# Kernel optimization log

Hardware: AMD Instinct MI355X
Metric: run time of the kernel (lower is better)

Reference implementation:

```python
"""Two-layer hybrid streaming-encoder trunk (chunk-causal, CHUNK = 64 frames).

Layer 0 (even): one combined input projection feeds two parallel head groups:
  A: chunked softmax attention, every frame attends its own chunk and the 8 previous
     chunks (a gathered 9-chunk key band), plus a per-head learned bias indexed by
     clipped relative distance;
  B: S5-style diagonal complex state-space layer (32 groups of 16 channels, one
     64-dim complex diagonal state per group, ZOH discretisation, associative scan),
     output Re(C x) + D u, then GELU and a sigmoid GLU.
  Outputs are concatenated and mapped by one output projection.
Layer 1 (odd): stick-breaking attention (16 heads, no softmax, no positional code,
  strictly causal), swept over 128-query blocks, then one output projection.
Every layer: post-norm DeepNorm residual x <- LN(alpha*x + f(x)) around the mixer and
around a dense SwiGLU FFN.

Input  x: (BATCH, SEQ, D_MODEL) float32.  Output: (BATCH, SEQ, D_MODEL).
"""
import math
import jax, jax.numpy as jnp
from jax import lax

D_MODEL = 1024
BATCH = 4
SEQ = 8192
DEPTH = 2

CHUNK = 64
LEFT_CHUNKS = 8
BAND_CHUNKS = LEFT_CHUNKS + 1
BAND_LEN = BAND_CHUNKS * CHUNK
HEAD_DIM = 64
MIX_A_WIDTH = D_MODEL // 2
MIX_B_WIDTH = D_MODEL - MIX_A_WIDTH
A_HEADS = MIX_A_WIDTH // HEAD_DIM
MAX_REL = 2 * CHUNK
SSM_GROUP = 16
SSM_GROUPS = MIX_B_WIDTH // SSM_GROUP
SSM_STATE = 64
DT_MIN = 1e-3
DT_MAX = 1e-1
C_WIDTH = D_MODEL
C_HEADS = C_WIDTH // HEAD_DIM
SB_BLOCK = 128
D_FF = -(-8 * D_MODEL // (3 * 256)) * 256
DEEPNORM_ALPHA = (2 * DEPTH) ** 0.25
DEEPNORM_BETA = (8 * DEPTH) ** -0.25
LN_EPS = 1e-5
N_EVEN = (DEPTH + 1) // 2
N_ODD = DEPTH // 2
EVEN_IN = 3 * MIX_A_WIDTH + MIX_B_WIDTH
ODD_IN = 3 * C_WIDTH


def layer_norm(x, g, b):
    xf = x.astype(jnp.float32)
    mu = jnp.mean(xf, axis=-1, keepdims=True)
    var = jnp.mean(jnp.square(xf - mu), axis=-1, keepdims=True)
    y = (xf - mu) * lax.rsqrt(var + LN_EPS) * g.astype(jnp.float32) + b.astype(jnp.float32)
    return y.astype(x.dtype)


def chunk_band_attention(q, k, v, rel_table):
    """q,k,v: (B, S, MIX_A_WIDTH); rel_table: (A_HEADS, 2*MAX_REL+1)."""
    b_, s_, _ = q.shape
    n_chunks = s_ // CHUNK

    def heads(t):
        return t.reshape(b_, n_chunks, CHUNK, A_HEADS, HEAD_DIM).transpose(0, 3, 1, 2, 4)

    band = jnp.arange(n_chunks)[:, None] + jnp.arange(BAND_CHUNKS)[None, :]
    valid = jnp.repeat(band >= LEFT_CHUNKS, CHUNK, axis=1)
    q_pos = LEFT_CHUNKS * CHUNK + jnp.arange(CHUNK)
    k_pos = jnp.arange(BAND_LEN)
    rel = jnp.clip(q_pos[:, None] - k_pos[None, :], -MAX_REL, MAX_REL) + MAX_REL
    bias = rel_table[:, rel].astype(jnp.float32)
    scale = HEAD_DIM ** -0.5
    pad = ((0, 0), (LEFT_CHUNKS, 0), (0, 0), (0, 0))

    def one_sequence(args):
        qh, kh, vh = args
        kb = jnp.pad(kh, pad)[:, band].reshape(A_HEADS, n_chunks, BAND_LEN, HEAD_DIM)
        vb = jnp.pad(vh, pad)[:, band].reshape(A_HEADS, n_chunks, BAND_LEN, HEAD_DIM)
        s = jnp.einsum('hcqd,hckd->hcqk', qh, kb).astype(jnp.float32) * scale + bias[:, None]
        s = jnp.where(valid[None, :, None, :], s, -1e30)
        p = jax.nn.softmax(s, axis=-1)
        return jnp.einsum('hcqk,hckd->hcqd', p.astype(vb.dtype), vb)

    o = lax.map(one_sequence, (heads(q), heads(k), heads(v)))
    return o.transpose(0, 2, 3, 1, 4).reshape(b_, s_, MIX_A_WIDTH)


def _complex_affine_combine(e1, e2):
    a1r, a1i, b1r, b1i = e1
    a2r, a2i, b2r, b2i = e2
    ar = a2r * a1r - a2i * a1i
    ai = a2r * a1i + a2i * a1r
    br = a2r * b1r - a2i * b1i + b2r
    bi = a2r * b1i + a2i * b1r + b2i
    return (ar, ai, br, bi)


def s5_mixer(u, lam_re, lam_im, b_re, b_im, c_re, c_im, d_skip, log_dt, glu_w, glu_b):
    """u: (B, S, MIX_B_WIDTH). lam_*: (G, P); b_*: (G, P, 16); c_*: (G, 16, P); d_skip: (G, 16); log_dt: (G,)."""
    b_, s_, _ = u.shape
    f32 = jnp.float32
    ug = u.reshape(b_, s_, SSM_GROUPS, SSM_GROUP).astype(f32)
    dt = jnp.exp(log_dt.astype(f32))[:, None]
    lr = lam_re.astype(f32)
    li = lam_im.astype(f32)
    mag = jnp.exp(lr * dt)
    ar = mag * jnp.cos(li * dt)
    ai = mag * jnp.sin(li * dt)
    den = lr * lr + li * li
    fr = ((ar - 1.0) * lr + ai * li) / den
    fi = (ai * lr - (ar - 1.0) * li) / den
    br_, bi_ = b_re.astype(f32), b_im.astype(f32)
    bbar_r = fr[..., None] * br_ - fi[..., None] * bi_
    bbar_i = fr[..., None] * bi_ + fi[..., None] * br_
    bu_r = jnp.einsum('bsgi,gpi->sbgp', ug, bbar_r)
    bu_i = jnp.einsum('bsgi,gpi->sbgp', ug, bbar_i)
    a_r = jnp.broadcast_to(ar[None, None], (s_, 1, SSM_GROUPS, SSM_STATE))
    a_i = jnp.broadcast_to(ai[None, None], (s_, 1, SSM_GROUPS, SSM_STATE))
    _, _, x_r, x_i = lax.associative_scan(_complex_affine_combine, (a_r, a_i, bu_r, bu_i), axis=0)
    y = (jnp.einsum('sbgp,gip->bsgi', x_r, c_re.astype(f32))
         - jnp.einsum('sbgp,gip->bsgi', x_i, c_im.astype(f32))
         + d_skip.astype(f32) * ug)
    y = jax.nn.gelu(y).reshape(b_, s_, MIX_B_WIDTH)
    y = y * jax.nn.sigmoid(y @ glu_w.astype(f32) + glu_b.astype(f32))
    return y.astype(u.dtype)


def stick_breaking_attention(q, k, v):
    """q,k,v: (B, S, C_WIDTH). A[t,s] = beta_ts * prod_{s<j<t}(1 - beta_tj), s < t."""
    b_, s_, _ = q.shape

    def heads(t):
        return t.reshape(b_, s_, C_HEADS, HEAD_DIM).transpose(0, 2, 1, 3)

    qh, kh, vh = heads(q), heads(k), heads(v)
    scale = HEAD_DIM ** -0.5
    outs = []
    for blk in range(s_ // SB_BLOCK):
        t0 = blk * SB_BLOCK
        end = t0 + SB_BLOCK
        qb = qh[:, :, t0:end]
        kp = kh[:, :, :end]
        vp = vh[:, :, :end]
        z = jnp.einsum('bhqd,bhkd->bhqk', qb, kp).astype(jnp.float32) * scale
        t_idx = t0 + jnp.arange(SB_BLOCK)
        s_idx = jnp.arange(end)
        strict = s_idx[None, :] < t_idx[:, None]
        log_keep = jnp.where(strict, jax.nn.log_sigmoid(-z), 0.0)
        rev = lax.cumsum(log_keep, axis=3, reverse=True)
        after = jnp.concatenate([rev[..., 1:], jnp.zeros_like(rev[..., :1])], axis=-1)
        w = jnp.where(strict, jnp.exp(jax.nn.log_sigmoid(z) + after), 0.0)
        outs.append(jnp.einsum('bhqk,bhkd->bhqd', w.astype(vp.dtype), vp))
    o = jnp.concatenate(outs, axis=2)
    return o.transpose(0, 2, 1, 3).reshape(b_, s_, C_WIDTH)


def swiglu(x, w1, w3, w2):
    return (jax.nn.silu(x @ w1) * (x @ w3)) @ w2


def setup_inputs(seed: int = 0) -> dict:
    key = jax.random.key(seed)
    ks = jax.random.split(key, 24)
    f32 = jnp.float32
    nrm = lambda k, shape, s: jax.random.normal(k, shape, f32) * s
    x = jax.random.normal(ks[0], (BATCH, SEQ, D_MODEL), f32)
    even_w_in = nrm(ks[1], (N_EVEN, D_MODEL, EVEN_IN), D_MODEL ** -0.5)
    even_rel_bias = nrm(ks[2], (N_EVEN, A_HEADS, 2 * MAX_REL + 1), 0.1)
    n_idx = jnp.arange(SSM_STATE, dtype=f32)
    ssm_lambda_re = -0.5 + nrm(ks[3], (N_EVEN, SSM_GROUPS, SSM_STATE), 0.01)
    ssm_lambda_im = jnp.broadcast_to(math.pi * n_idx, (N_EVEN, SSM_GROUPS, SSM_STATE)).astype(f32)
    b_scale = (2 * SSM_GROUP) ** -0.5
    ssm_b_re = nrm(ks[4], (N_EVEN, SSM_GROUPS, SSM_STATE, SSM_GROUP), b_scale)
    ssm_b_im = nrm(ks[5], (N_EVEN, SSM_GROUPS, SSM_STATE, SSM_GROUP), b_scale)
    c_scale = (2 * SSM_STATE) ** -0.5
    ssm_c_re = nrm(ks[6], (N_EVEN, SSM_GROUPS, SSM_GROUP, SSM_STATE), c_scale)
    ssm_c_im = nrm(ks[7], (N_EVEN, SSM_GROUPS, SSM_GROUP, SSM_STATE), c_scale)
    ssm_d = nrm(ks[8], (N_EVEN, SSM_GROUPS, SSM_GROUP), 1.0)
    ssm_log_dt = jax.random.uniform(ks[9], (N_EVEN, SSM_GROUPS), f32, math.log(DT_MIN), math.log(DT_MAX))
    ssm_glu_w = nrm(ks[10], (N_EVEN, MIX_B_WIDTH, MIX_B_WIDTH), MIX_B_WIDTH ** -0.5)
    ssm_glu_b = nrm(ks[11], (N_EVEN, MIX_B_WIDTH), 0.01)
    even_w_out = nrm(ks[12], (N_EVEN, D_MODEL, D_MODEL), DEEPNORM_BETA * D_MODEL ** -0.5)
    odd_w_in = nrm(ks[13], (N_ODD, D_MODEL, ODD_IN), D_MODEL ** -0.5)
    odd_w_out = nrm(ks[14], (N_ODD, C_WIDTH, D_MODEL), DEEPNORM_BETA * C_WIDTH ** -0.5)
    ffn_w1 = nrm(ks[15], (DEPTH, D_MODEL, D_FF), D_MODEL ** -0.5)
    ffn_w3 = nrm(ks[16], (DEPTH, D_MODEL, D_FF), D_MODEL ** -0.5)
    ffn_w2 = nrm(ks[17], (DEPTH, D_FF, D_MODEL), DEEPNORM_BETA * D_FF ** -0.5)
    ln_mix_g = 1.0 + nrm(ks[18], (DEPTH, D_MODEL), 0.01)
    ln_mix_b = nrm(ks[19], (DEPTH, D_MODEL), 0.01)
    ln_ffn_g = 1.0 + nrm(ks[20], (DEPTH, D_MODEL), 0.01)
    ln_ffn_b = nrm(ks[21], (DEPTH, D_MODEL), 0.01)
    return {"x": x, "even_w_in": even_w_in, "even_rel_bias": even_rel_bias,
            "ssm_lambda_re": ssm_lambda_re, "ssm_lambda_im": ssm_lambda_im,
            "ssm_b_re": ssm_b_re, "ssm_b_im": ssm_b_im, "ssm_c_re": ssm_c_re, "ssm_c_im": ssm_c_im,
            "ssm_d": ssm_d, "ssm_log_dt": ssm_log_dt, "ssm_glu_w": ssm_glu_w, "ssm_glu_b": ssm_glu_b,
            "even_w_out": even_w_out, "odd_w_in": odd_w_in, "odd_w_out": odd_w_out,
            "ffn_w1": ffn_w1, "ffn_w3": ffn_w3, "ffn_w2": ffn_w2,
            "ln_mix_g": ln_mix_g, "ln_mix_b": ln_mix_b, "ln_ffn_g": ln_ffn_g, "ln_ffn_b": ln_ffn_b}


def reference(x, even_w_in, even_rel_bias, ssm_lambda_re, ssm_lambda_im, ssm_b_re, ssm_b_im,
              ssm_c_re, ssm_c_im, ssm_d, ssm_log_dt, ssm_glu_w, ssm_glu_b, even_w_out,
              odd_w_in, odd_w_out, ffn_w1, ffn_w3, ffn_w2, ln_mix_g, ln_mix_b, ln_ffn_g, ln_ffn_b):
    h = x
    for layer in range(DEPTH):
        if layer % 2 == 0:
            e = layer // 2
            proj = h @ even_w_in[e]
            qa, ka, va, ub = jnp.split(proj, [MIX_A_WIDTH, 2 * MIX_A_WIDTH, 3 * MIX_A_WIDTH], axis=-1)
            oa = chunk_band_attention(qa, ka, va, even_rel_bias[e])
            ob = s5_mixer(ub, ssm_lambda_re[e], ssm_lambda_im[e], ssm_b_re[e], ssm_b_im[e],
                          ssm_c_re[e], ssm_c_im[e], ssm_d[e], ssm_log_dt[e], ssm_glu_w[e], ssm_glu_b[e])
            mix = jnp.concatenate([oa, ob], axis=-1) @ even_w_out[e]
        else:
            o = layer // 2
            qc, kc, vc = jnp.split(h @ odd_w_in[o], 3, axis=-1)
            mix = stick_breaking_attention(qc, kc, vc) @ odd_w_out[o]
        h = layer_norm(DEEPNORM_ALPHA * h + mix, ln_mix_g[layer], ln_mix_b[layer])
        ffn = swiglu(h, ffn_w1[layer], ffn_w3[layer], ffn_w2[layer])
        h = layer_norm(DEEPNORM_ALPHA * h + ffn, ln_ffn_g[layer], ln_ffn_b[layer])
    return h
```

## Files before the change

kernel.hip:

```cpp
#include <hip/hip_runtime.h>
#include <hip/hip_cooperative_groups.h>
#include <cstdio>
#include <cstdint>
namespace cg = cooperative_groups;
#ifndef REP_PRO
#define REP_PRO 1
#define REP_S5 1
#define REP_CA 1
#define REP_SB 1
#define REP_SYNC 1
#endif
namespace pg8 {
#define PG8_LAS __attribute__((address_space(3)))
typedef unsigned short bf16_t;
typedef short bf16x8 __attribute__((ext_vector_type(8)));
typedef float f32x4 __attribute__((ext_vector_type(4)));
typedef unsigned u32x4 __attribute__((ext_vector_type(4)));
constexpr int BM = 256, BK = 64, HALF = 128, HTB = HALF * BK * 2  , STAGE_BYTES = 8 * HTB, NXCD = 8, WGM = 8;

__host__ __device__ __forceinline__ int lds_byte(int r, int c) { const int st = (r >> 4) * 2 + (c >> 5), rr = r & 15, cc = c & 31, ob = rr * 64 + cc * 2; return st * 1024 + (ob ^ (((ob >> 9) & 1) << 5)); }
__host__ __device__ __forceinline__ void stage_rc(int b, int& R, int& C) { const int st = b / 1024, sb = b % 1024, swz = sb ^ (((sb >> 9) & 1) << 5); R = (st >> 1) * 16 + swz / 64; C = (st & 1) * 32 + (swz % 64) / 2; }
__host__ __device__ __forceinline__ int perm32(int rho) { const int n = rho >> 4, i = rho & 15; return 8 * (i >> 2) + 4 * n + (i & 3); }

struct Unit { int pm, pn; };
// ... 79 lines not shown
            PG8_LDB(B0, 0, 0); PG8_LDB(B1, 0, 1); PG8_SCHED; PG8_LDA(At, 0, 0); PG8_STAGE(PG8_SA(1, 1), a1 + hstep, voffA);
            PG8_WAIT_V(8); PG8_WAIT_L(0); PG8_BAR; PG8_MMA(0, 0, At, B0); PG8_MMA(0, 1, At, B1); PG8_BAR; PG8_SCHED;
            PG8_LDA(At, 0, 1); PG8_STAGE(PG8_SB(0, 0), b2, voffB); PG8_STAGE(PG8_SB(0, 1), b2 + hstep, voffB); PG8_STAGE(PG8_SA(0, 0), a2, voffA);
            PG8_WAIT_V(8); PG8_WAIT_L(0); PG8_BAR; PG8_MMA(1, 0, At, B0); PG8_MMA(1, 1, At, B1); PG8_BAR; PG8_SCHED;
            PG8_LDB(B0, 1, 0); PG8_LDB(B1, 1, 1); PG8_SCHED; PG8_LDA(At, 1, 0); PG8_STAGE(PG8_SA(0, 1), a2 + hstep, voffA);
            PG8_WAIT_V(8); PG8_WAIT_L(0); PG8_BAR; PG8_MMA(0, 0, At, B0); PG8_MMA(0, 1, At, B1); PG8_BAR; PG8_SCHED;
            PG8_LDA(At, 1, 1); PG8_STAGE(PG8_SB(1, 0), b3, voffB); PG8_STAGE(PG8_SB(1, 1), b3 + hstep, voffB); PG8_STAGE(PG8_SA(1, 0), a3, voffA);
            PG8_WAIT_V(8); PG8_WAIT_L(0); PG8_BAR; PG8_MMA(1, 0, At, B0); PG8_MMA(1, 1, At, B1); PG8_BAR; PG8_SCHED;
            } else {
            PG8_LDB(B0, 0, 0); PG8_SCHED; PG8_LDA(At, 0, 0); PG8_STAGE(PG8_SA(1, 1), a1 + hstep, voffA);
            PG8_WAIT_L(8); PG8_BAR; PG8_WAIT_L(0); PG8_MMA(0, 0, At, B0); PG8_BAR; PG8_SCHED;
            PG8_LDB(B1, 0, 1); PG8_STAGE(PG8_SB(0, 0), b2, voffB);
            PG8_BAR; PG8_WAIT_L(0); PG8_MMA(0, 1, At, B1); PG8_BAR;
            PG8_LDA(At, 0, 1); PG8_STAGE(PG8_SA(0, 0), a2, voffA);
            PG8_BAR; PG8_WAIT_L(0); PG8_MMA(1, 0, At, B0); PG8_BAR; PG8_SCHED;
            PG8_STAGE(PG8_SB(0, 1), b2 + hstep, voffB);
            PG8_WAIT_V(6); PG8_BAR; PG8_MMA(1, 1, At, B1); PG8_BAR;
            PG8_LDB(B0, 1, 0); PG8_SCHED; PG8_LDA(At, 1, 0); PG8_STAGE(PG8_SA(0, 1), a2 + hstep, voffA);
            PG8_WAIT_L(8); PG8_BAR; PG8_WAIT_L(0); PG8_MMA(0, 0, At, B0); PG8_BAR; PG8_SCHED;
            PG8_LDB(B1, 1, 1); PG8_STAGE(PG8_SB(1, 0), b3, voffB);
            PG8_BAR; PG8_WAIT_L(0); PG8_MMA(0, 1, At, B1); PG8_BAR;
            PG8_LDA(At, 1, 1); PG8_STAGE(PG8_SA(1, 0), a3, voffA);
            PG8_BAR; PG8_WAIT_L(0); PG8_MMA(1, 0, At, B0); PG8_BAR; PG8_SCHED;
            PG8_STAGE(PG8_SB(1, 1), b3 + hstep, voffB);
            PG8_WAIT_V(6); PG8_BAR; PG8_MMA(1, 1, At, B1); PG8_BAR;
            }
        }
        if constexpr (ALIGN_EPI) { if (wr == 0) PG8_BAR; }
        if constexpr (!Epi::AFTER_DRAIN) { E(acc, cur, wr, wc, fr, fq); S.done(cur); }
        if (!has_next) break;
#pragma unroll
        for (int a = 0; a < 2; ++a)
#pragma unroll
            for (int b = 0; b < 2; ++b)
#pragma unroll
                for (int m = 0; m < 4; ++m)
#pragma unroll
                    for (int n = 0; n < 2; ++n) acc[a][b][m][n] = (f32x4){0.f, 0.f, 0.f, 0.f};
        cur = nxt; cA = nA; cB = nB; ++ui;
        if constexpr (ALIGN_EPI) { if (wr == 1) PG8_BAR; }
    }
    PG8_WAIT_V(0);
    if constexpr (!ALIGN_EPI) { if (wr == 0) PG8_BAR; }
    PG8_BAR;
    if constexpr (Epi::AFTER_DRAIN) { E.fused(acc, cur, wr, wc, fr, fq, lds, wid, lane); S.done(cur); }
#undef PG8_SA
#undef PG8_SB
#undef PG8_STAGE
#undef PG8_LDA
#undef PG8_LDB
#undef PG8_MMA
#undef PG8_WAIT_V
#undef PG8_WAIT_L
#undef PG8_BAR
#undef PG8_SCHED
}
}

#define LAS __attribute__((address_space(3)))
typedef pg8::bf16_t bf16_t;
typedef pg8::bf16x8 bf16x8;
typedef pg8::f32x4 f32x4;
typedef pg8::u32x4 u32x4;
typedef float f32x16 __attribute__((ext_vector_type(16)));
typedef float f32x2 __attribute__((ext_vector_type(2)));
typedef unsigned u32x2 __attribute__((ext_vector_type(2)));

constexpr int NB = 4, SEQ = 8192, DM = 1024, MTOK = NB * SEQ;
constexpr int DFF = 2816;
constexpr int NGRP = 32, NST = 64, GCH = 16, NCHK = SEQ / 64;
constexpr float LOG2E = 1.4426950408889634f;
constexpr float QSCALE = 0.125f * LOG2E;
constexpr float ALPHA = 1.4142135623730951f;
constexpr float LN_EPS = 1e-5f;

constexpr size_t MiB = 1u << 20;
constexpr size_t WS_S5P = 1 * MiB, WS_S5S = 2 * MiB, WS_S5X = 10 * MiB;
constexpr size_t WS_WQKU0 = 18 * MiB, WS_WV0 = 21 * MiB, WS_WGLU = 22 * MiB, WS_WOUT0 = 23 * MiB, WS_W13_0 = 25 * MiB, WS_W2_0 = 36 * MiB;
constexpr size_t WS_WQK1 = 42 * MiB, WS_WV1 = 46 * MiB, WS_WOUT1 = 48 * MiB, WS_W13_1 = 50 * MiB, WS_W2_1 = 61 * MiB;
constexpr size_t WS_HB = 68 * MiB, WS_PROJ = 132 * MiB, WS_VT = 260 * MiB, WS_HID = 132 * MiB, WS_MIX = 324 * MiB, WS_YG = 388 * MiB, WS_END = 420 * MiB;
constexpr size_t S5P_ABAR = 0, S5P_AL = 16384, S5P_BBAR = 65536, S5P_CMAT = 65536 + 262144, S5P_BIAS = S5P_CMAT + 131072;
constexpr int BIAS_LD = 260;

constexpr int LDS_BYTES = 131072 + 1024;

__device__ __forceinline__ float bf2f(unsigned short h) { return __uint_as_float(((unsigned)h) << 16); }
__device__ __forceinline__ unsigned pk2(float lo, float hi) { return pg8::cvt_pk_bf16(lo, hi); }
__device__ __forceinline__ float fast_exp2(float x) { return __builtin_amdgcn_exp2f(x); }
__device__ __forceinline__ float fast_log2(float x) { return __builtin_amdgcn_logf(x); }
__device__ __forceinline__ float fast_rcp(float x) { return __builtin_amdgcn_rcpf(x); }
__device__ __forceinline__ float sigmoidf_(float v) { return fast_rcp(1.0f + fast_exp2(-v * LOG2E)); }

struct EpiStoreBf16 {
    static constexpr bool PERM = true, AFTER_DRAIN = false;
    bf16_t* O; int ldc; int scale_cols; float scale0;
    __device__ __forceinline__ void operator()(const f32x4 (&acc)[2][2][4][2], const pg8::Unit& u, int wr, int wc, int fr, int fq) const {
        const int row0 = u.pm * 256 + wr * 64 + fr, col0 = u.pn * 256 + wc * 32 + 8 * fq;
        const float sc = (u.pn * 256 < scale_cols) ? scale0 : 1.0f;
#pragma unroll
        for (int ai = 0; ai < 2; ++ai)
#pragma unroll
            for (int m = 0; m < 4; ++m) { bf16_t* rowp = O + (size_t)(row0 + ai * 128 + m * 16) * ldc + col0;
#pragma unroll
                for (int bj = 0; bj < 2; ++bj) { const f32x4 v0 = acc[ai][bj][m][0] * sc, v1 = acc[ai][bj][m][1] * sc; u32x4 w;
                    w.x = pk2(v0[0], v0[1]); w.y = pk2(v0[2], v0[3]); w.z = pk2(v1[0], v1[1]); w.w = pk2(v1[2], v1[3]);
                    *(u32x4*)(rowp + bj * 128) = w; } }
    }
};
struct EpiSwiglu {
    static constexpr bool PERM = true, AFTER_DRAIN = false;
    bf16_t* O; int ldc;
    __device__ __forceinline__ void operator()(const f32x4 (&acc)[2][2][4][2], const pg8::Unit& u, int wr, int wc, int fr, int fq) const {
        const int row0 = u.pm * 256 + wr * 64 + fr, col0 = u.pn * 128 + wc * 32 + 8 * fq;
#pragma unroll
        for (int ai = 0; ai < 2; ++ai)
#pragma unroll
            for (int m = 0; m < 4; ++m) { bf16_t* rowp = O + (size_t)(row0 + ai * 128 + m * 16) * ldc + col0; float h[8];
#pragma unroll
                for (int n = 0; n < 2; ++n)
#pragma unroll
                    for (int e = 0; e < 4; ++e) { const float a = acc[ai][0][m][n][e], b = acc[ai][1][m][n][e]; h[n * 4 + e] = a * sigmoidf_(a) * b; }
                u32x4 w; w.x = pk2(h[0], h[1]); w.y = pk2(h[2], h[3]); w.z = pk2(h[4], h[5]); w.w = pk2(h[6], h[7]);
                *(u32x4*)rowp = w; }
    }
};
struct EpiResF32 {
    static constexpr bool PERM = false, AFTER_DRAIN = false;
    const float* res; float* out; float alpha;
    __device__ __forceinline__ void operator()(const f32x4 (&acc)[2][2][4][2], const pg8::Unit& u, int wr, int wc, int fr, int fq) const {
        const int col0 = u.pn * 256 + wc * 32 + 4 * fq;
#pragma unroll
        for (int ai = 0; ai < 2; ++ai)
#pragma unroll
            for (int m = 0; m < 4; ++m) { const size_t off = (size_t)(u.pm * 256 + ai * 128 + wr * 64 + m * 16 + fr) * DM + col0;
#pragma unroll
                for (int bj = 0; bj < 2; ++bj)
#pragma unroll
                    for (int n = 0; n < 2; ++n) { const f32x4 rs = *(const f32x4*)(res + off + bj * 128 + n * 16); *(f32x4*)(out + off + bj * 128 + n * 16) = rs * alpha + acc[ai][bj][m][n]; } }
    }
};
struct EpiGlu {
    static constexpr bool PERM = true, AFTER_DRAIN = false;
    const bf16_t* YG; const float* bias; bf16_t* O;
    __device__ __forceinline__ void operator()(const f32x4 (&acc)[2][2][4][2], const pg8::Unit& u, int wr, int wc, int fr, int fq) const {
        const int row0 = u.pm * 256 + wr * 64 + fr, col0 = u.pn * 256 + wc * 32 + 8 * fq;
#pragma unroll
        for (int ai = 0; ai < 2; ++ai)
#pragma unroll
            for (int m = 0; m < 4; ++m) { const size_t row = (size_t)(row0 + ai * 128 + m * 16);
#pragma unroll
                for (int bj = 0; bj < 2; ++bj) { const int c = col0 + bj * 128;
                    const u32x4 y = *(const u32x4*)(YG + row * 512 + c); const f32x4 b0 = *(const f32x4*)(bias + c), b1 = *(const f32x4*)(bias + c + 4);
                    const f32x4 v0 = acc[ai][bj][m][0] + b0, v1 = acc[ai][bj][m][1] + b1; float o[8];
                    o[0] = bf2f(y.x & 0xffff) * sigmoidf_(v0[0]); o[1] = bf2f(y.x >> 16) * sigmoidf_(v0[1]); o[2] = bf2f(y.y & 0xffff) * sigmoidf_(v0[2]); o[3] = bf2f(y.y >> 16) * sigmoidf_(v0[3]);
                    o[4] = bf2f(y.z & 0xffff) * sigmoidf_(v1[0]); o[5] = bf2f(y.z >> 16) * sigmoidf_(v1[1]); o[6] = bf2f(y.w & 0xffff) * sigmoidf_(v1[2]); o[7] = bf2f(y.w >> 16) * sigmoidf_(v1[3]);
                    u32x4 w; w.x = pk2(o[0], o[1]); w.y = pk2(o[2], o[3]); w.z = pk2(o[4], o[5]); w.w = pk2(o[6], o[7]);
                    *(u32x4*)(O + row * DM + 512 + c) = w; } }
    }
};

__device__ __forceinline__ void transpose_item(const float* W, int ldw, int K, bf16_t* WT, int dst_row0, LAS float* scr, int k0, int n0, int lane) {
#pragma unroll 8
    for (int i = 0; i < 32; ++i) { const int kk = 2 * i + (lane >> 5); scr[kk * 33 + (lane & 31)] = W[(size_t)(k0 + kk) * ldw + n0 + (lane & 31)]; }
    asm volatile("s_waitcnt lgkmcnt(0)" ::: "memory");
    const int c = lane & 7;
#pragma unroll
    for (int j = 0; j < 4; ++j) { const int n = (lane >> 3) + 8 * j; const LAS float* s = scr + (8 * c) * 33 + n;
// ... 190 lines not shown
        S[(size_t)it * NST + I.lane] = (f32x2){xr, xi};
        asm volatile("s_waitcnt lgkmcnt(0)" ::: "memory");
    }
}
__device__ __forceinline__ void phase_s5b(const Ctx& C) {
    const Ids I = phase_ids();
    const f32x2* S = wsp<f32x2>(C, WS_S5S); f32x2* X = wsp<f32x2>(C, WS_S5X);
    for (int it = I.gw; it < NB * NGRP; it += I.ngw) {
        const int g = it % NGRP; const f32x2 AL = wsp<f32x2>(C, WS_S5P + S5P_AL)[g * NST + I.lane];
        float xr = 0.f, xi = 0.f; const size_t base = (size_t)it * NCHK * NST + I.lane;
#pragma unroll 1
        for (int c0 = 0; c0 < NCHK; c0 += 16) { f32x2 s[16];
#pragma unroll
            for (int j = 0; j < 16; ++j) s[j] = S[base + (size_t)(c0 + j) * NST];
#pragma unroll
            for (int j = 0; j < 16; ++j) { X[base + (size_t)(c0 + j) * NST] = (f32x2){xr, xi}; const float nr = AL.x * xr - AL.y * xi + s[j].x, ni = AL.x * xi + AL.y * xr + s[j].y; xr = nr; xi = ni; } }
    }
}
__device__ __forceinline__ void phase_s5c(const Ctx& C) {
    const Ids I = phase_ids();
    LAS float* ut = (LAS float*)(C.lds + I.wave * S5_WAVE_LDS); LAS bf16_t* xt = (LAS bf16_t*)(C.lds + I.wave * S5_WAVE_LDS + 4096);
    const bf16_t* proj = wsp<bf16_t>(C, WS_PROJ); const f32x2* Xin = wsp<f32x2>(C, WS_S5X); bf16_t* YG = wsp<bf16_t>(C, WS_YG);
    const int l16 = I.lane & 15, kq = I.lane >> 4;
    for (int it = I.gw; it < NB * NGRP * NCHK; it += I.ngw) {
        const int c = it % NCHK, g = (it / NCHK) % NGRP, b = it / (NCHK * NGRP);
        const f32x2 A = wsp<f32x2>(C, WS_S5P + S5P_ABAR)[g * NST + I.lane];
        f32x2 bb[16]; { const f32x4* bp = (const f32x4*)(wsp<f32x2>(C, WS_S5P + S5P_BBAR) + (size_t)(g * NST + I.lane) * GCH);
#pragma unroll
            for (int i = 0; i < 8; ++i) { const f32x4 t = bp[i]; bb[2 * i] = (f32x2){t[0], t[1]}; bb[2 * i + 1] = (f32x2){t[2], t[3]}; } }
        bf16x8 cf[4]; { const bf16_t* cm = wsp<bf16_t>(C, WS_S5P + S5P_CMAT) + (size_t)(g * GCH + l16) * 128 + 8 * kq;
#pragma unroll
            for (int ks = 0; ks < 4; ++ks) cf[ks] = *(const bf16x8*)(cm + ks * 32); }
        const f32x4 dsk = *(const f32x4*)(C.in[9] + g * GCH + 4 * kq);
        s5_load_u(C, I, ut, proj, b, g, c);
        const f32x2 x0 = Xin[(size_t)it * NST + I.lane]; float xr = x0.x, xi = x0.y;
#pragma unroll 1
        for (int half = 0; half < 2; ++half) {
#pragma unroll 4
            for (int tt = 0; tt < 32; ++tt) { S5_STEP(half * 32 + tt);
                const unsigned w = pk2(xr, xi); xt[tt * S5_XLD + I.lane] = (bf16_t)(w & 0xffff); xt[tt * S5_XLD + 64 + I.lane] = (bf16_t)(w >> 16); }
            asm volatile("s_waitcnt lgkmcnt(0)" ::: "memory");
#pragma unroll
            for (int tb = 0; tb < 2; ++tb) { f32x4 acc = {0.f, 0.f, 0.f, 0.f};
#pragma unroll
                for (int ks = 0; ks < 4; ++ks) { const bf16x8 xf = *(const LAS bf16x8*)(xt + (tb * 16 + l16) * S5_XLD + ks * 32 + 8 * kq); acc = __builtin_amdgcn_mfma_f32_16x16x32_bf16(cf[ks], xf, acc, 0, 0, 0); }
                const int t = half * 32 + tb * 16 + l16; const f32x4 uu = *(const LAS f32x4*)(ut + t * 16 + 4 * kq);
                float y[4];
#pragma unroll
                for (int e = 0; e < 4; ++e) { const float v = acc[e] + dsk[e] * uu[e]; const float z = 1.5957691216057308f * (v + 0.044715f * v * v * v); y[e] = v * fast_rcp(1.0f + fast_exp2(-z * LOG2E)); }
                u32x2 w; w.x = pk2(y[0], y[1]); w.y = pk2(y[2], y[3]);
                *(u32x2*)(YG + (size_t)(b * SEQ + c * 64 + t) * 512 + g * GCH + 4 * kq) = w; }
            asm volatile("s_waitcnt lgkmcnt(0)" ::: "memory");
        }
    }
}

__device__ __forceinline__ int crow(int r, int hi) { return (r & 3) + 8 * (r >> 2) + 4 * hi; }
__device__ __forceinline__ f32x16 qk32(const bf16_t* kp, const bf16x8 (&qr)[4]) {
    f32x16 p = {0.f, 0.f, 0.f, 0.f, 0.f, 0.f, 0.f, 0.f, 0.f, 0.f, 0.f, 0.f, 0.f, 0.f, 0.f, 0.f};
#pragma unroll
    for (int d0 = 0; d0 < 4; ++d0) { const bf16x8 kf = *(const bf16x8*)(kp + d0 * 16); p = __builtin_amdgcn_mfma_f32_32x32x16_bf16(kf, qr[d0], p, 0, 0, 0); }
    return p;
}
__device__ __forceinline__ bf16x8 pack8(const f32x16& p, int s) {
    u32x4 w; w.x = pk2(p[8 * s + 0], p[8 * s + 1]); w.y = pk2(p[8 * s + 2], p[8 * s + 3]); w.z = pk2(p[8 * s + 4], p[8 * s + 5]); w.w = pk2(p[8 * s + 6], p[8 * s + 7]);
    return __builtin_bit_cast(bf16x8, w);
}
__device__ __forceinline__ void pv64(f32x16 (&o)[2], const bf16_t* vt, size_t vstride32, const f32x16& p0, const f32x16& p1) {
#pragma unroll
    for (int ks = 0; ks < 4; ++ks) { const bf16x8 pb = (ks < 2) ? pack8(p0, ks & 1) : pack8(p1, ks & 1);
#pragma unroll
        for (int db = 0; db < 2; ++db) { const bf16_t* vp = vt + db * vstride32 + 32 * (ks >> 1) + 16 * (ks & 1);
            const u32x2 lo = *(const u32x2*)vp, hi = *(const u32x2*)(vp + 8); const u32x4 w = {lo.x, lo.y, hi.x, hi.y};
            o[db] = __builtin_amdgcn_mfma_f32_32x32x16_bf16(__builtin_bit_cast(bf16x8, w), pb, o[db], 0, 0, 0); } }
}
__device__ __forceinline__ void store_ot(bf16_t* orow, const f32x16 (&o)[2], float sc, int hi) {
#pragma unroll
    for (int db = 0; db < 2; ++db)
#pragma unroll
        for (int a = 0; a < 4; ++a) { u32x2 w; w.x = pk2(o[db][4 * a] * sc, o[db][4 * a + 1] * sc); w.y = pk2(o[db][4 * a + 2] * sc, o[db][4 * a + 3] * sc); *(u32x2*)(orow + db * 32 + 8 * a + 4 * hi) = w; }
}
__device__ __forceinline__ float half_lo(float v, float& up) { auto rr = __builtin_amdgcn_permlane32_swap(__float_as_uint(v), __float_as_uint(v), false, false); up = __uint_as_float(rr[1]); return __uint_as_float(rr[0]); }

__device__ __forceinline__ void phase_chunk_attn(const Ctx& C) {
    const Ids I = phase_ids();
    const bf16_t* proj = wsp<bf16_t>(C, WS_PROJ); const bf16_t* VT = wsp<bf16_t>(C, WS_VT); bf16_t* MIX = wsp<bf16_t>(C, WS_MIX);
    LAS float* btab = (LAS float*)(C.lds + 104448);
    { const float* src = wsp<float>(C, WS_S5P + S5P_BIAS); for (int i = I.tid; i < 8 * BIAS_LD; i += 512) btab[i] = ((i % BIAS_LD) < 257) ? src[i] : 0.f; }
    __syncthreads();
    const int r32 = I.lane & 31, hi = I.lane >> 5;
    for (int it = I.gw; it < NB * 128 * 8 * 2; it += I.ngw) {
        const int qh = it & 1, h = (it >> 1) & 7, c = (it >> 4) & 127, b = it >> 11;
        const int q0 = c * 64 + qh * 32;
        const size_t rowq = (size_t)b * SEQ + q0 + r32;
        bf16x8 qr[4];
#pragma unroll
        for (int d0 = 0; d0 < 4; ++d0) qr[d0] = *(const bf16x8*)(proj + rowq * 1536 + h * 64 + d0 * 16 + 8 * hi);
        const LAS float* tb = btab + h * BIAS_LD;
        f32x16 o[2]; o[0] = (f32x16){0.f, 0.f, 0.f, 0.f, 0.f, 0.f, 0.f, 0.f, 0.f, 0.f, 0.f, 0.f, 0.f, 0.f, 0.f, 0.f}; o[1] = o[0];
        float m = -1e30f, l = 0.f;
        const int qpos = q0 + r32;
#pragma unroll 1
        for (int kc = (c >= 8 ? c - 8 : 0); kc <= c; ++kc) {
            const int kb = kc * 64;
            const bf16_t* kp = proj + ((size_t)b * SEQ + kb + r32) * 1536 + 512 + h * 64 + 8 * hi;
            f32x16 p0 = qk32(kp, qr), p1 = qk32(kp + (size_t)32 * 1536, qr);
            float mx = -1e30f;
#pragma unroll
            for (int r = 0; r < 16; ++r) { const int d0 = qpos - (kb + crow(r, hi)); const int i0 = min(max(d0, -128), 128) + 128, i1 = min(max(d0 - 32, -128), 128) + 128;
                p0[r] += tb[i0]; p1[r] += tb[i1]; mx = fmaxf(mx, fmaxf(p0[r], p1[r])); }
            { float up; const float lo = half_lo(mx, up); mx = fmaxf(lo, up); }
            const float mn = fmaxf(m, mx), alpha = fast_exp2(m - mn); m = mn;
            float ls = 0.f;
#pragma unroll
            for (int r = 0; r < 16; ++r) { p0[r] = fast_exp2(p0[r] - mn); p1[r] = fast_exp2(p1[r] - mn); ls += p0[r] + p1[r]; }
            l = l * alpha + ls;
#pragma unroll
            for (int r = 0; r < 16; ++r) { o[0][r] *= alpha; o[1][r] *= alpha; }
            pv64(o, VT + (size_t)(h * 64 + r32) * MTOK + (size_t)b * SEQ + kb + 4 * hi, (size_t)32 * MTOK, p0, p1);
        }
        { float up; const float lo = half_lo(l, up); l = lo + up; }
        store_ot(MIX + rowq * DM + h * 64, o, fast_rcp(l), hi);
    }
}

__device__ __forceinline__ void sb_suffix(f32x16& v, float& carry, int hi) {
    float tot[4], oth[4];
#pragma unroll
    for (int a = 0; a < 4; ++a) { const float s3 = v[4 * a + 3], s2 = v[4 * a + 2] + s3, s1 = v[4 * a + 1] + s2, s0 = v[4 * a] + s1; v[4 * a + 3] = s3; v[4 * a + 2] = s2; v[4 * a + 1] = s1; v[4 * a] = s0;
        float up; const float lo = half_lo(s0, up); tot[a] = lo + up; oth[a] = up; }
    float T = carry;
#pragma unroll
    for (int a = 3; a >= 0; --a) { const float base = T + (hi == 0 ? oth[a] : 0.f); v[4 * a] += base; v[4 * a + 1] += base; v[4 * a + 2] += base; v[4 * a + 3] += base; T += tot[a]; }
    carry = T;
}
__device__ __forceinline__ void phase_sb_attn(const Ctx& C) {
    const Ids I = phase_ids();
    const bf16_t* proj = wsp<bf16_t>(C, WS_PROJ); const bf16_t* VT = wsp<bf16_t>(C, WS_VT); bf16_t* MIX = wsp<bf16_t>(C, WS_MIX);
    const int r32 = I.lane & 31, hi = I.lane >> 5;
    for (int it = I.gw; it < NB * 16 * 256; it += I.ngw) {
        const int h = it & 15, qb = 255 - ((it >> 4) & 255), b = it >> 12;
        const int q0 = qb * 32, tq = q0 + r32;
        const size_t rowq = (size_t)b * SEQ + q0 + r32;
        bf16x8 qr[4];
#pragma unroll
        for (int d0 = 0; d0 < 4; ++d0) qr[d0] = *(const bf16x8*)(proj + rowq * 2048 + h * 64 + d0 * 16 + 8 * hi);
        f32x16 o[2]; o[0] = (f32x16){0.f, 0.f, 0.f, 0.f, 0.f, 0.f, 0.f, 0.f, 0.f, 0.f, 0.f, 0.f, 0.f, 0.f, 0.f, 0.f}; o[1] = o[0];
        float carry = 0.f;
#pragma unroll 1
        for (int kb = (q0 >> 6) << 6; kb >= 0; kb -= 64) {
            const bf16_t* kp = proj + ((size_t)b * SEQ + kb + r32) * 2048 + 1024 + h * 64 + 8 * hi;
            f32x16 z0 = qk32(kp, qr), z1 = qk32(kp + (size_t)32 * 2048, qr);
            f32x16 s0, s1;
#pragma unroll
            for (int r = 0; r < 16; ++r) { const int k0 = kb + crow(r, hi);
                const float a0 = z0[r], a1 = z1[r];
                const float sp0 = fmaxf(a0, 0.f) + fast_log2(1.0f + fast_exp2(-fabsf(a0))), sp1 = fmaxf(a1, 0.f) + fast_log2(1.0f + fast_exp2(-fabsf(a1)));
                s0[r] = (k0 < tq) ? sp0 : 0.f; s1[r] = (k0 + 32 < tq) ? sp1 : 0.f; }
            sb_suffix(s1, carry, hi); sb_suffix(s0, carry, hi);
#pragma unroll
            for (int r = 0; r < 16; ++r) { const int k0 = kb + crow(r, hi);
                z0[r] = (k0 < tq) ? fast_exp2(z0[r] - s0[r]) : 0.f; z1[r] = (k0 + 32 < tq) ? fast_exp2(z1[r] - s1[r]) : 0.f; }
            pv64(o, VT + (size_t)(h * 64 + r32) * MTOK + (size_t)b * SEQ + kb + 4 * hi, (size_t)32 * MTOK, z0, z1);
            if (__all(carry >= 150.0f)) break;
        }
        store_ot(MIX + rowq * DM + h * 64, o, 1.0f, hi);
    }
}

struct Params { const float* in[23]; float* out; unsigned char* ws; };
#define GSYNC() xcd_barrier(bar)
template <int K, class Epi> __device__ __forceinline__ void run_gemm(const Ctx& C, const bf16_t* A, const bf16_t* Bt, int M, int N, const Epi& E) {
    pg8::Gemm g{A, Bt, M, N, K}; pg8::StaticOrder S; S.init(M, N, (int)gridDim.x, (int)blockIdx.x);
    pg8::gemm_phase<Epi, pg8::StaticOrder, true, true, K>(C.lds, g, S, E);
}
__global__ void __launch_bounds__(512, 2) fwd_megakernel(Params P) {
    extern __shared__ __attribute__((aligned(16))) unsigned char lds_raw[];
    cg::grid_group grid = cg::this_grid();
    Ctx C;
#pragma unroll
    for (int i = 0; i < 23; ++i) C.in[i] = P.in[i];
    C.out = P.out; C.ws = P.ws; C.lds = (LAS unsigned char*)lds_raw;
    volatile LAS unsigned* bst = (volatile LAS unsigned*)(C.lds + 131072);
    if (threadIdx.x < 64) bst[threadIdx.x] = 0u;
    __syncthreads();
    XcdBarrier bar = xcd_barrier_post((unsigned*)C.ws + 4096, bst + 8);
    grid.sync();
    bf16_t* HB = wsp<bf16_t>(C, WS_HB); bf16_t* PROJ = wsp<bf16_t>(C, WS_PROJ); bf16_t* VT = wsp<bf16_t>(C, WS_VT); bf16_t* MIX = wsp<bf16_t>(C, WS_MIX); bf16_t* HID = wsp<bf16_t>(C, WS_HID);

    for (int rep_ = 0; rep_ < REP_PRO; ++rep_) phase_prologue(C);
    for (int rep_ = 0; rep_ < REP_SYNC; ++rep_) GSYNC();
#pragma unroll
    for (int layer = 0; layer < 2; ++layer) {
        { const int nqk = layer ? 2048 : 1536, nv = layer ? 1024 : 512;
          EpiStoreBf16 E1{PROJ, nqk, layer ? 1024 : 512, QSCALE};
          run_gemm<1024>(C, HB, wsp<bf16_t>(C, layer ? WS_WQK1 : WS_WQKU0), MTOK, nqk, E1);
          EpiStoreBf16 E2{VT, MTOK, 0, 1.0f};
          run_gemm<1024>(C, wsp<bf16_t>(C, layer ? WS_WV1 : WS_WV0), HB, nv, MTOK, E2); }
        GSYNC();
        if (layer == 0) {
            for (int rep_ = 0; rep_ < REP_S5; ++rep_) phase_s5a(C);
            GSYNC();
            phase_s5b(C);
            for (int rep_ = 0; rep_ < REP_CA; ++rep_) phase_chunk_attn(C);
            GSYNC();
            for (int rep_ = 0; rep_ < REP_S5; ++rep_) phase_s5c(C);
            GSYNC();
            { EpiGlu E{wsp<bf16_t>(C, WS_YG), C.in[12], MIX}; run_gemm<512>(C, wsp<bf16_t>(C, WS_YG), wsp<bf16_t>(C, WS_WGLU), MTOK, 512, E); }
        } else {
            for (int rep_ = 0; rep_ < REP_SB; ++rep_) phase_sb_attn(C);
        }
        GSYNC();
        { EpiResF32 E{layer ? C.out : C.in[0], C.out, ALPHA}; run_gemm<1024>(C, MIX, wsp<bf16_t>(C, layer ? WS_WOUT1 : WS_WOUT0), MTOK, DM, E); }
        GSYNC();
        phase_ln(C, C.out, HB, C.in[19] + layer * DM, C.in[20] + layer * DM);
        GSYNC();
        { EpiSwiglu E{HID, DFF}; run_gemm<1024>(C, HB, wsp<bf16_t>(C, layer ? WS_W13_1 : WS_W13_0), MTOK, 2 * DFF, E); }
        GSYNC();
        { EpiResF32 E{C.out, C.out, ALPHA}; run_gemm<2816>(C, HID, wsp<bf16_t>(C, layer ? WS_W2_1 : WS_W2_0), MTOK, DM, E); }
        GSYNC();
        phase_ln(C, C.out, HB, C.in[21] + layer * DM, C.in[22] + layer * DM);
        if (layer == 0) GSYNC();
    }
}

extern "C" void kernel_launch(void* const* d_in, const int* in_sizes, int n_in, void* d_out, int out_size, void* d_ws, size_t ws_size, hipStream_t stream) {
    static int grid = 0;
    if (grid == 0) {
        if (n_in != 23 || out_size != MTOK * DM || ws_size < WS_END) { fprintf(stderr, "kernel_launch: unexpected shapes (n_in %d, out %d, ws %zu)\n", n_in, out_size, ws_size); grid = -1; return; }
        int dev = 0, cus = 0, per_cu = 0;
        hipGetDevice(&dev); hipDeviceGetAttribute(&cus, hipDeviceAttributeMultiprocessorCount, dev);
        hipFuncSetAttribute((const void*)fwd_megakernel, hipFuncAttributeMaxDynamicSharedMemorySize, LDS_BYTES);
        hipOccupancyMaxActiveBlocksPerMultiprocessor(&per_cu, (const void*)fwd_megakernel, 512, LDS_BYTES);
        if (per_cu < 1) { fprintf(stderr, "kernel_launch: occupancy query says %d blocks per CU\n", per_cu); per_cu = 1; }
        grid = cus * 1;
        (void)hipGetLastError();
    }
    if (grid < 0) return;
    if (hipMemsetAsync(d_ws, 0, 1u << 20, stream) != hipSuccess) { fprintf(stderr, "kernel_launch: memset failed\n"); return; }
    Params p{};
    for (int i = 0; i < 23; ++i) p.in[i] = (const float*)d_in[i];
    p.out = (float*)d_out; p.ws = (unsigned char*)d_ws;
    void* args[] = {&p};
    hipError_t e = hipLaunchCooperativeKernel((const void*)fwd_megakernel, dim3(grid), dim3(512), args, LDS_BYTES, stream);
    if (e != hipSuccess) fprintf(stderr, "cooperative launch failed: %s (grid %d)\n", hipGetErrorString(e), grid);
}
```

Baseline: 2.640 ms.

## Stage K/V tiles in LDS with double buffering for chunk and stick-breaking attention

Both attention phases now assign one workgroup per (batch, query chunk, head group of 4), so the 8 waves share K and V tiles. The tiles are loaded cooperatively into a double-buffered, padded LDS stage, with a register prefetch of the next tile overlapping the MFMA work. This removes redundant per-wave global loads of K/V. The cost is a block-wide barrier per key tile, a larger LDS footprint that may reduce occupancy, and stick-breaking early exit now needs every wave in the block to agree.

```diff
diff --git a/kernel.hip b/kernel.hip
--- a/kernel.hip
+++ b/kernel.hip
@@ -185,7 +185,7 @@
 constexpr size_t S5P_ABAR = 0, S5P_AL = 16384, S5P_BBAR = 65536, S5P_CMAT = 65536 + 262144, S5P_BIAS = S5P_CMAT + 131072;
 constexpr int BIAS_LD = 260;
 
-constexpr int LDS_BYTES = 131072 + 1024;
+constexpr int LDS_CTL_OFF = 156672, LDS_BYTES = LDS_CTL_OFF + 1024;
 
 __device__ __forceinline__ float bf2f(unsigned short h) { return __uint_as_float(((unsigned)h) << 16); }
 __device__ __forceinline__ unsigned pk2(float lo, float hi) { return pg8::cvt_pk_bf16(lo, hi); }
@@ -542,29 +542,64 @@
 }
 __device__ __forceinline__ float half_lo(float v, float& up) { auto rr = __builtin_amdgcn_permlane32_swap(__float_as_uint(v), __float_as_uint(v), false, false); up = __uint_as_float(rr[1]); return __uint_as_float(rr[0]); }
 
+constexpr int AT_ROWB = 144, AT_HEADB = 2 * 64 * AT_ROWB, AT_STAGEB = 4 * AT_HEADB, AT_BIAS_OFF = 2 * AT_STAGEB;
+struct AtStage { u32x4 k[4], v[4]; };
+__device__ __forceinline__ void at_load(AtStage& R, const bf16_t* kbase, int ldk, const bf16_t* vbase, int tid) {
+#pragma unroll
+    for (int i = 0; i < 4; ++i) { const int idx = tid + 512 * i, row = idx >> 5, c16 = idx & 31; R.k[i] = *(const u32x4*)(kbase + (size_t)row * ldk + c16 * 8); }
+#pragma unroll
+    for (int i = 0; i < 4; ++i) { const int idx = tid + 512 * i, vrow = idx >> 3, c16 = idx & 7; R.v[i] = *(const u32x4*)(vbase + (size_t)vrow * MTOK + c16 * 8); }
+}
+__device__ __forceinline__ void at_store(const AtStage& R, LAS unsigned char* st, int tid) {
+#pragma unroll
+    for (int i = 0; i < 4; ++i) { const int idx = tid + 512 * i, row = idx >> 5, c16 = idx & 31; *(LAS u32x4*)(st + (c16 >> 3) * AT_HEADB + row * AT_ROWB + (c16 & 7) * 16) = R.k[i]; }
+#pragma unroll
+    for (int i = 0; i < 4; ++i) { const int idx = tid + 512 * i, vrow = idx >> 3, c16 = idx & 7; *(LAS u32x4*)(st + (vrow >> 6) * AT_HEADB + 9216 + (vrow & 63) * AT_ROWB + c16 * 16) = R.v[i]; }
+}
+__device__ __forceinline__ f32x16 qk32_lds(const LAS unsigned char* kp, const bf16x8 (&qr)[4]) {
+    f32x16 p = {0.f, 0.f, 0.f, 0.f, 0.f, 0.f, 0.f, 0.f, 0.f, 0.f, 0.f, 0.f, 0.f, 0.f, 0.f, 0.f};
+#pragma unroll
+    for (int d0 = 0; d0 < 4; ++d0) { const bf16x8 kf = *(const LAS bf16x8*)(kp + d0 * 32); p = __builtin_amdgcn_mfma_f32_32x32x16_bf16(kf, qr[d0], p, 0, 0, 0); }
+    return p;
+}
+__device__ __forceinline__ void pv64_lds(f32x16 (&o)[2], const LAS unsigned char* vp, const f32x16& p0, const f32x16& p1) {
+#pragma unroll
+    for (int ks = 0; ks < 4; ++ks) { const bf16x8 pb = (ks < 2) ? pack8(p0, ks & 1) : pack8(p1, ks & 1);
+#pragma unroll
+        for (int db = 0; db < 2; ++db) { const LAS unsigned char* a = vp + db * 32 * AT_ROWB + 64 * (ks >> 1) + 32 * (ks & 1);
+            const u32x2 lo = *(const LAS u32x2*)a, hi = *(const LAS u32x2*)(a + 16); const u32x4 w = {lo.x, lo.y, hi.x, hi.y};
+            o[db] = __builtin_amdgcn_mfma_f32_32x32x16_bf16(__builtin_bit_cast(bf16x8, w), pb, o[db], 0, 0, 0); } }
+}
+
 __device__ __forceinline__ void phase_chunk_attn(const Ctx& C) {
     const Ids I = phase_ids();
     const bf16_t* proj = wsp<bf16_t>(C, WS_PROJ); const bf16_t* VT = wsp<bf16_t>(C, WS_VT); bf16_t* MIX = wsp<bf16_t>(C, WS_MIX);
-    LAS float* btab = (LAS float*)(C.lds + 104448);
+    LAS float* btab = (LAS float*)(C.lds + AT_BIAS_OFF);
     { const float* src = wsp<float>(C, WS_S5P + S5P_BIAS); for (int i = I.tid; i < 8 * BIAS_LD; i += 512) btab[i] = ((i % BIAS_LD) < 257) ? src[i] : 0.f; }
     __syncthreads();
-    const int r32 = I.lane & 31, hi = I.lane >> 5;
-    for (int it = I.gw; it < NB * 128 * 8 * 2; it += I.ngw) {
-        const int qh = it & 1, h = (it >> 1) & 7, c = (it >> 4) & 127, b = it >> 11;
-        const int q0 = c * 64 + qh * 32;
+    const int r32 = I.lane & 31, hi = I.lane >> 5, hh = I.wave >> 1, qh = I.wave & 1;
+    for (int it = blockIdx.x; it < NB * 128 * 2; it += gridDim.x) {
+        const int hg = it & 1, c = (it >> 1) & 127, b = it >> 8, h = hg * 4 + hh;
+        const int q0 = c * 64 + qh * 32, kc0 = (c >= 8) ? c - 8 : 0, nt = c - kc0 + 1;
         const size_t rowq = (size_t)b * SEQ + q0 + r32;
+        const bf16_t* kbase = proj + ((size_t)b * SEQ + kc0 * 64) * 1536 + 512 + hg * 256; const bf16_t* vbase = VT + (size_t)(hg * 256) * MTOK + (size_t)b * SEQ + kc0 * 64;
+        AtStage R; at_load(R, kbase, 1536, vbase, I.tid);
         bf16x8 qr[4];
 #pragma unroll
         for (int d0 = 0; d0 < 4; ++d0) qr[d0] = *(const bf16x8*)(proj + rowq * 1536 + h * 64 + d0 * 16 + 8 * hi);
+        at_store(R, C.lds, I.tid);
+        __syncthreads();
         const LAS float* tb = btab + h * BIAS_LD;
         f32x16 o[2]; o[0] = (f32x16){0.f, 0.f, 0.f, 0.f, 0.f, 0.f, 0.f, 0.f, 0.f, 0.f, 0.f, 0.f, 0.f, 0.f, 0.f, 0.f}; o[1] = o[0];
         float m = -1e30f, l = 0.f;
         const int qpos = q0 + r32;
 #pragma unroll 1
-        for (int kc = (c >= 8 ? c - 8 : 0); kc <= c; ++kc) {
-            const int kb = kc * 64;
-            const bf16_t* kp = proj + ((size_t)b * SEQ + kb + r32) * 1536 + 512 + h * 64 + 8 * hi;
-            f32x16 p0 = qk32(kp, qr), p1 = qk32(kp + (size_t)32 * 1536, qr);
+        for (int t = 0; t < nt; ++t) {
+            const int kb = (kc0 + t) * 64; const bool has_next = (t + 1 < nt);
+            if (has_next) at_load(R, kbase + (size_t)(t + 1) * 64 * 1536, 1536, vbase + (t + 1) * 64, I.tid);
+            const LAS unsigned char* st = C.lds + (t & 1) * AT_STAGEB + hh * AT_HEADB;
+            const LAS unsigned char* kp = st + r32 * AT_ROWB + hi * 16;
+            f32x16 p0 = qk32_lds(kp, qr), p1 = qk32_lds(kp + 32 * AT_ROWB, qr);
             float mx = -1e30f;
 #pragma unroll
             for (int r = 0; r < 16; ++r) { const int d0 = qpos - (kb + crow(r, hi)); const int i0 = min(max(d0, -128), 128) + 128, i1 = min(max(d0 - 32, -128), 128) + 128;
@@ -577,7 +612,9 @@
             l = l * alpha + ls;
 #pragma unroll
             for (int r = 0; r < 16; ++r) { o[0][r] *= alpha; o[1][r] *= alpha; }
-            pv64(o, VT + (size_t)(h * 64 + r32) * MTOK + (size_t)b * SEQ + kb + 4 * hi, (size_t)32 * MTOK, p0, p1);
+            pv64_lds(o, st + 9216 + r32 * AT_ROWB + hi * 8, p0, p1);
+            if (has_next) at_store(R, C.lds + ((t + 1) & 1) * AT_STAGEB, I.tid);
+            __syncthreads();
         }
         { float up; const float lo = half_lo(l, up); l = lo + up; }
         store_ot(MIX + rowq * DM + h * 64, o, fast_rcp(l), hi);
@@ -597,20 +634,27 @@
 __device__ __forceinline__ void phase_sb_attn(const Ctx& C) {
     const Ids I = phase_ids();
     const bf16_t* proj = wsp<bf16_t>(C, WS_PROJ); const bf16_t* VT = wsp<bf16_t>(C, WS_VT); bf16_t* MIX = wsp<bf16_t>(C, WS_MIX);
-    const int r32 = I.lane & 31, hi = I.lane >> 5;
-    for (int it = I.gw; it < NB * 16 * 256; it += I.ngw) {
-        const int h = it & 15, qb = 255 - ((it >> 4) & 255), b = it >> 12;
-        const int q0 = qb * 32, tq = q0 + r32;
+    const int r32 = I.lane & 31, hi = I.lane >> 5, hh = I.wave >> 1, qh = I.wave & 1;
+    for (int it = blockIdx.x; it < NB * 128 * 4; it += gridDim.x) {
+        const int hg = it & 3, qb = 127 - ((it >> 2) & 127), b = it >> 9, h = hg * 4 + hh;
+        const int q0 = qb * 64 + qh * 32, tq = q0 + r32;
         const size_t rowq = (size_t)b * SEQ + q0 + r32;
+        const bf16_t* kbase = proj + ((size_t)b * SEQ + qb * 64) * 2048 + 1024 + hg * 256; const bf16_t* vbase = VT + (size_t)(hg * 256) * MTOK + (size_t)b * SEQ + qb * 64;
+        AtStage R; at_load(R, kbase, 2048, vbase, I.tid);
         bf16x8 qr[4];
 #pragma unroll
         for (int d0 = 0; d0 < 4; ++d0) qr[d0] = *(const bf16x8*)(proj + rowq * 2048 + h * 64 + d0 * 16 + 8 * hi);
+        at_store(R, C.lds, I.tid);
+        __syncthreads();
         f32x16 o[2]; o[0] = (f32x16){0.f, 0.f, 0.f, 0.f, 0.f, 0.f, 0.f, 0.f, 0.f, 0.f, 0.f, 0.f, 0.f, 0.f, 0.f, 0.f}; o[1] = o[0];
         float carry = 0.f;
 #pragma unroll 1
-        for (int kb = (q0 >> 6) << 6; kb >= 0; kb -= 64) {
-            const bf16_t* kp = proj + ((size_t)b * SEQ + kb + r32) * 2048 + 1024 + h * 64 + 8 * hi;
-            f32x16 z0 = qk32(kp, qr), z1 = qk32(kp + (size_t)32 * 2048, qr);
+        for (int t = 0;; ++t) {
+            const int kb = (qb - t) * 64; const bool has_next = (kb >= 64);
+            if (has_next) at_load(R, kbase - (size_t)(t + 1) * 64 * 2048, 2048, vbase - (t + 1) * 64, I.tid);
+            const LAS unsigned char* st = C.lds + (t & 1) * AT_STAGEB + hh * AT_HEADB;
+            const LAS unsigned char* kp = st + r32 * AT_ROWB + hi * 16;
+            f32x16 z0 = qk32_lds(kp, qr), z1 = qk32_lds(kp + 32 * AT_ROWB, qr);
             f32x16 s0, s1;
 #pragma unroll
             for (int r = 0; r < 16; ++r) { const int k0 = kb + crow(r, hi);
@@ -621,8 +665,10 @@
 #pragma unroll
             for (int r = 0; r < 16; ++r) { const int k0 = kb + crow(r, hi);
                 z0[r] = (k0 < tq) ? fast_exp2(z0[r] - s0[r]) : 0.f; z1[r] = (k0 + 32 < tq) ? fast_exp2(z1[r] - s1[r]) : 0.f; }
-            pv64(o, VT + (size_t)(h * 64 + r32) * MTOK + (size_t)b * SEQ + kb + 4 * hi, (size_t)32 * MTOK, z0, z1);
-            if (__all(carry >= 150.0f)) break;
+            pv64_lds(o, st + 9216 + r32 * AT_ROWB + hi * 8, z0, z1);
+            if (has_next) at_store(R, C.lds + ((t + 1) & 1) * AT_STAGEB, I.tid);
+            const int done = __syncthreads_and(carry >= 150.0f);
+            if (!has_next || done) break;
         }
         store_ot(MIX + rowq * DM + h * 64, o, 1.0f, hi);
     }
@@ -641,7 +687,7 @@
 #pragma unroll
     for (int i = 0; i < 23; ++i) C.in[i] = P.in[i];
     C.out = P.out; C.ws = P.ws; C.lds = (LAS unsigned char*)lds_raw;
-    volatile LAS unsigned* bst = (volatile LAS unsigned*)(C.lds + 131072);
+    volatile LAS unsigned* bst = (volatile LAS unsigned*)(C.lds + LDS_CTL_OFF);
     if (threadIdx.x < 64) bst[threadIdx.x] = 0u;
     __syncthreads();
     XcdBarrier bar = xcd_barrier_post((unsigned*)C.ws + 4096, bst + 8);
```

After: 2.422 ms. 1.09x faster.
